# Kernel tuning notes

Measured on AMD Instinct MI355X. Metric: run time of the kernel, lower is better.

Reference implementation:

```python
import jax, jax.numpy as jnp
from jax import lax

D_MODEL = 1024
BATCH = 8
SEQ = 2048
DEPTH = 1
DEC_BATCH = 16
DEC_SEQ = 16
PAST_LEN = 2048

CHUNK = 64
EPS = 1e-6
LRU_WIDTH = 512
LRU_BLOCKS = 8
LRU_BLOCK_DIM = LRU_WIDTH // LRU_BLOCKS
CONV_W = 4
LRU_C = 8.0
N_HEADS = 8
N_KV_HEADS = 2
HEAD_DIM = 64
GQ = N_HEADS // N_KV_HEADS
ATTN_WIDTH = N_HEADS * HEAD_DIM
KV_WIDTH = N_KV_HEADS * HEAD_DIM
WINDOW = 128
WINDOW_CHUNKS = WINDOW // CHUNK
MIX_WIDTH = LRU_WIDTH + ATTN_WIDTH
IN_WIDTH = 2 * LRU_WIDTH + ATTN_WIDTH + 2 * KV_WIDTH
PEER_HEADS = 8
N_KEYS = 128
N_EXPERTS = N_KEYS * N_KEYS
PEER_TOPK = 16
D_QUERY = 256
D_HALF = D_QUERY // 2
PEER_BLOCK = 128


def rmsnorm(x, g):
    xf = x.astype(jnp.float32)
    xf = xf * lax.rsqrt(jnp.mean(xf * xf, axis=-1, keepdims=True) + EPS)
    return xf.astype(x.dtype) * g


def project_inputs(xn, w_in, q_g, k_g):
    B, T, _ = xn.shape
    z = xn @ w_in
    o1 = LRU_WIDTH
    o2 = o1 + LRU_WIDTH
    o3 = o2 + ATTN_WIDTH
    o4 = o3 + KV_WIDTH
    u = z[..., :o1]
    gate = z[..., o1:o2]
    q = rmsnorm(z[..., o2:o3].reshape(B, T, N_HEADS, HEAD_DIM), q_g)
    k = rmsnorm(z[..., o3:o4].reshape(B, T, N_KV_HEADS, HEAD_DIM), k_g)
    v = z[..., o4:].reshape(B, T, N_KV_HEADS, HEAD_DIM)
    return u, gate, q, k, v


def causal_conv(u, buf, w, b):
    T = u.shape[1]
    full = jnp.concatenate([buf, u], axis=1)
    out = b + sum(full[:, j:j + T] * w[j] for j in range(CONV_W))
    return out, full[:, -(CONV_W - 1):]


def rg_lru(xc, h0, wa, ba, wi, bi, lam):
    B, T, _ = xc.shape
    xb = xc.reshape(B, T, LRU_BLOCKS, LRU_BLOCK_DIM)
    r = jax.nn.sigmoid(jnp.einsum('btnd,nde->btne', xb, wa).reshape(B, T, LRU_WIDTH) + ba)
    ig = jax.nn.sigmoid(jnp.einsum('btnd,nde->btne', xb, wi).reshape(B, T, LRU_WIDTH) + bi)
    log_a = -LRU_C * r.astype(jnp.float32) * jax.nn.softplus(-lam.astype(jnp.float32))
    a = jnp.exp(log_a)
    drive = jnp.sqrt(-jnp.expm1(2.0 * log_a)) * (ig * xc).astype(jnp.float32)

    def combine(lhs, rhs):
        return (lhs[0] * rhs[0], rhs[0] * lhs[1] + rhs[1])

    a_cum, h = lax.associative_scan(combine, (a, drive), axis=1)
    h = h + a_cum * h0.astype(jnp.float32)[:, None, :]
    return h.astype(xc.dtype), h[:, -1].astype(h0.dtype)


def recurrent_group(u, gate, conv_buf, h0, conv_w, conv_b, wa, ba, wi, bi, lam):
    xc, new_buf = causal_conv(u, conv_buf, conv_w, conv_b)
    h, h_last = rg_lru(xc, h0, wa, ba, wi, bi, lam)
    return h * jax.nn.gelu(gate), new_buf, h_last


def sink_softmax(s, sink_b):
    m = jnp.maximum(jnp.max(s, axis=-1, keepdims=True), sink_b)
    p = jnp.exp(s - m)
    return p / (jnp.sum(p, axis=-1, keepdims=True) + jnp.exp(sink_b - m))


def attention_prompt(q, k, v, sinks):
    B, S = q.shape[:2]
    NC = S // CHUNK
    KB = (WINDOW_CHUNKS + 1) * CHUNK
    qc = q.reshape(B, NC, CHUNK, N_KV_HEADS, GQ, HEAD_DIM)

    def band(t):
        tc = t.reshape(B, NC, CHUNK, N_KV_HEADS, HEAD_DIM)
        tp = jnp.concatenate([jnp.zeros_like(tc[:, :WINDOW_CHUNKS]), tc], axis=1)
        return jnp.concatenate([tp[:, j:j + NC] for j in range(WINDOW_CHUNKS + 1)], axis=2)

    kb, vb = band(k), band(v)
    key_chunk = jnp.arange(NC)[:, None] - WINDOW_CHUNKS + jnp.arange(KB)[None, :] // CHUNK
    valid = (key_chunk >= 0)[None, :, None, None, None, :]
    s = jnp.einsum('bncgrd,bnkgd->bngrck', qc, kb).astype(jnp.float32) * (HEAD_DIM ** -0.5)
    s = jnp.where(valid, s, -jnp.inf)
    sink_b = sinks.astype(jnp.float32).reshape(N_KV_HEADS, GQ)[None, None, :, :, None, None]
    p = sink_softmax(s, sink_b).astype(v.dtype)
    o = jnp.einsum('bngrck,bnkgd->bncgrd', p, vb).reshape(B, S, ATTN_WIDTH)
    return o, k[:, -WINDOW:], v[:, -WINDOW:]


def attention_sample(q, k, v, cache_k, cache_v, sinks):
    B, T = q.shape[:2]
    kf = jnp.concatenate([cache_k, k], axis=1)
    vf = jnp.concatenate([cache_v, v], axis=1)
    qg = q.reshape(B, T, N_KV_HEADS, GQ, HEAD_DIM)
    s = jnp.einsum('btgrd,bkgd->bgrtk', qg, kf).astype(jnp.float32) * (HEAD_DIM ** -0.5)
    sink_b = sinks.astype(jnp.float32).reshape(N_KV_HEADS, GQ)[None, :, :, None, None]
    p = sink_softmax(s, sink_b).astype(v.dtype)
    o = jnp.einsum('bgrtk,bkgd->btgrd', p, vf).reshape(B, T, ATTN_WIDTH)
    return o, kf[:, -WINDOW:], vf[:, -WINDOW:]


def merge_groups(x, lru_out, attn_out, g_lru, g_attn, w_out):
    cat = jnp.concatenate([rmsnorm(lru_out, g_lru), rmsnorm(attn_out, g_attn)], axis=-1)
    return x + cat @ w_out


def peer(xn, w_query, sub_keys1, sub_keys2, expert_u, expert_v):
    T = xn.shape[0]
    q = (xn @ w_query).reshape(T, PEER_HEADS, 2, D_HALF)
    s1 = jnp.einsum('thd,kd->thk', q[:, :, 0], sub_keys1).astype(jnp.float32)
    s2 = jnp.einsum('thd,kd->thk', q[:, :, 1], sub_keys2).astype(jnp.float32)
    v1, i1 = lax.top_k(s1, PEER_TOPK)
    v2, i2 = lax.top_k(s2, PEER_TOPK)
    cand_s = (v1[..., :, None] + v2[..., None, :]).reshape(T, PEER_HEADS, PEER_TOPK * PEER_TOPK)
    cand_i = (i1[..., :, None] * N_KEYS + i2[..., None, :]).reshape(T, PEER_HEADS, PEER_TOPK * PEER_TOPK)
    top_s, top_pos = lax.top_k(cand_s, PEER_TOPK)
    idx = jnp.take_along_axis(cand_i, top_pos, axis=-1)
    gates = jax.nn.softmax(top_s, axis=-1)
    u = expert_u[idx]
    act = jax.nn.gelu(jnp.einsum('thkd,td->thk', u, xn).astype(jnp.float32))
    return jnp.einsum('thk,thkd->td', (gates * act).astype(xn.dtype), expert_v[idx])


def setup_inputs(seed: int = 0) -> dict:
    key = jax.random.key(seed)
    ks = jax.random.split(key, 32)
    f = jnp.float32
    nrm = lambda k, shape, sc: jax.random.normal(k, shape, f) * sc
    cache_win = min(WINDOW, PAST_LEN)
    a8 = jax.random.uniform(ks[12], (DEPTH, LRU_WIDTH), f, minval=0.9, maxval=0.999)
    a_base = a8 ** (1.0 / LRU_C)
    lam = jnp.log(a_base) - jnp.log1p(-a_base)
    return {
        "x_prompt": nrm(ks[0], (BATCH, SEQ, D_MODEL), 1.0),
        "x_sample": nrm(ks[1], (DEC_BATCH, DEC_SEQ, D_MODEL), 1.0),
        "cache_attn_k": nrm(ks[2], (DEPTH, DEC_BATCH, cache_win, N_KV_HEADS, HEAD_DIM), 1.0),
        "cache_attn_v": nrm(ks[3], (DEPTH, DEC_BATCH, cache_win, N_KV_HEADS, HEAD_DIM), 1.0),
        "state_conv": nrm(ks[4], (DEPTH, DEC_BATCH, CONV_W - 1, LRU_WIDTH), 1.0),
        "state_lru": nrm(ks[5], (DEPTH, DEC_BATCH, LRU_WIDTH), 0.5),
        "ln1_g": 1.0 + nrm(ks[6], (DEPTH, D_MODEL), 0.02),
        "w_in": nrm(ks[7], (DEPTH, D_MODEL, IN_WIDTH), D_MODEL ** -0.5),
        "conv_w": nrm(ks[8], (DEPTH, CONV_W, LRU_WIDTH), CONV_W ** -0.5),
        "conv_b": nrm(ks[9], (DEPTH, LRU_WIDTH), 0.01),
        "lru_wa": nrm(ks[10], (DEPTH, LRU_BLOCKS, LRU_BLOCK_DIM, LRU_BLOCK_DIM), LRU_BLOCK_DIM ** -0.5),
        "lru_ba": nrm(ks[11], (DEPTH, LRU_WIDTH), 0.01),
        "lru_wi": nrm(ks[13], (DEPTH, LRU_BLOCKS, LRU_BLOCK_DIM, LRU_BLOCK_DIM), LRU_BLOCK_DIM ** -0.5),
        "lru_bi": nrm(ks[14], (DEPTH, LRU_WIDTH), 0.01),
        "lru_lambda": lam,
        "q_norm_g": 1.0 + nrm(ks[15], (DEPTH, HEAD_DIM), 0.02),
        "k_norm_g": 1.0 + nrm(ks[16], (DEPTH, HEAD_DIM), 0.02),
        "attn_sinks": nrm(ks[17], (DEPTH, N_HEADS), 0.5),
        "g_lru_out": 1.0 + nrm(ks[18], (DEPTH, LRU_WIDTH), 0.02),
        "g_attn_out": 1.0 + nrm(ks[19], (DEPTH, ATTN_WIDTH), 0.02),
        "w_out": nrm(ks[20], (DEPTH, MIX_WIDTH, D_MODEL), MIX_WIDTH ** -0.5),
        "ln2_g": 1.0 + nrm(ks[21], (DEPTH, D_MODEL), 0.02),
        "peer_w_query": nrm(ks[22], (DEPTH, D_MODEL, PEER_HEADS * D_QUERY), D_MODEL ** -0.5),
        "peer_sub_keys1": nrm(ks[23], (DEPTH, N_KEYS, D_HALF), D_HALF ** -0.5),
        "peer_sub_keys2": nrm(ks[24], (DEPTH, N_KEYS, D_HALF), D_HALF ** -0.5),
        "peer_u": nrm(ks[25], (DEPTH, N_EXPERTS, D_MODEL), D_MODEL ** -0.5),
        "peer_v": nrm(ks[26], (DEPTH, N_EXPERTS, D_MODEL), 0.1),
    }


def reference(x_prompt, x_sample, cache_attn_k, cache_attn_v, state_conv, state_lru,
              ln1_g, w_in, conv_w, conv_b, lru_wa, lru_ba, lru_wi, lru_bi, lru_lambda,
              q_norm_g, k_norm_g, attn_sinks, g_lru_out, g_attn_out, w_out, ln2_g,
              peer_w_query, peer_sub_keys1, peer_sub_keys2, peer_u, peer_v):
    y_p, y_s = x_prompt, x_sample
    Bp, Sp = y_p.shape[:2]
    Bs, Ts = y_s.shape[:2]
    nk_p, nv_p, nc_p, nh_p = [], [], [], []
    nk_s, nv_s, nc_s, nh_s = [], [], [], []
    for l in range(DEPTH):
        lru_args = (conv_w[l], conv_b[l], lru_wa[l], lru_ba[l], lru_wi[l], lru_bi[l], lru_lambda[l])
        peer_args = (peer_w_query[l], peer_sub_keys1[l], peer_sub_keys2[l], peer_u[l], peer_v[l])

        u, gate, q, k, v = project_inputs(rmsnorm(y_p, ln1_g[l]), w_in[l], q_norm_g[l], k_norm_g[l])
        zero_buf = jnp.zeros((Bp, CONV_W - 1, LRU_WIDTH), y_p.dtype)
        zero_h = jnp.zeros((Bp, LRU_WIDTH), y_p.dtype)
        lru_out, cbuf, h_last = recurrent_group(u, gate, zero_buf, zero_h, *lru_args)
        attn_out, kbuf, vbuf = attention_prompt(q, k, v, attn_sinks[l])
        y_p = merge_groups(y_p, lru_out, attn_out, g_lru_out[l], g_attn_out[l], w_out[l])
        xn2 = rmsnorm(y_p, ln2_g[l]).reshape(-1, PEER_BLOCK, D_MODEL)
        ffn = lax.map(lambda blk: peer(blk, *peer_args), xn2)
        y_p = y_p + ffn.reshape(Bp, Sp, D_MODEL)
        nk_p.append(kbuf); nv_p.append(vbuf); nc_p.append(cbuf); nh_p.append(h_last)

        u, gate, q, k, v = project_inputs(rmsnorm(y_s, ln1_g[l]), w_in[l], q_norm_g[l], k_norm_g[l])
        lru_out, cbuf, h_last = recurrent_group(u, gate, state_conv[l], state_lru[l], *lru_args)
        attn_out, kbuf, vbuf = attention_sample(q, k, v, cache_attn_k[l], cache_attn_v[l], attn_sinks[l])
        y_s = merge_groups(y_s, lru_out, attn_out, g_lru_out[l], g_attn_out[l], w_out[l])
        xn2 = rmsnorm(y_s, ln2_g[l]).reshape(Bs * Ts, D_MODEL)
        y_s = y_s + peer(xn2, *peer_args).reshape(Bs, Ts, D_MODEL)
        nk_s.append(kbuf); nv_s.append(vbuf); nc_s.append(cbuf); nh_s.append(h_last)

    return (y_p, y_s,
            jnp.stack(nk_p), jnp.stack(nv_p), jnp.stack(nc_p), jnp.stack(nh_p),
            jnp.stack(nk_s), jnp.stack(nv_s), jnp.stack(nc_s), jnp.stack(nh_s))
```

## Files before the change

### kernel.hip

```cpp
#include <hip/hip_runtime.h>
#include <hip/hip_cooperative_groups.h>
#include <cstdio>
namespace cg = cooperative_groups;

#define DI __device__ __forceinline__
typedef __bf16 bf2_t __attribute__((ext_vector_type(2)));
typedef float fl2_t __attribute__((ext_vector_type(2)));
typedef short bf16x8 __attribute__((ext_vector_type(8)));
typedef float f32x16 __attribute__((ext_vector_type(16)));
typedef unsigned short u16;
typedef unsigned u32x4 __attribute__((ext_vector_type(4)));
#define MFMA32(a, b, c) __builtin_amdgcn_mfma_f32_32x32x16_bf16((a), (b), (c), 0, 0, 0)

constexpr int TP = 16384, TS = 256, TT = 16640;
constexpr float EPS = 1e-6f;
constexpr float USCALE = 512.0f, VSCALE = 64.0f;

constexpr size_t O_Y = 0;
constexpr size_t O_KP = 17039360, O_VP = 17170432, O_CONVP = 17301504, O_LRUP = 17313792;
constexpr size_t O_KS = 17317888, O_VS = 17580032, O_CONVS = 17842176, O_LRUS = 17866752;

constexpr size_t al(size_t x) { return (x + 255) & ~size_t(255); }
constexpr size_t W_WTIN = 0;
constexpr size_t W_WTOUT = W_WTIN + al(1792ull * 1024 * 2);
// ... 288 lines not shown
        } else {
          int ms = m - TP, t = ms & 15;
          if (t >= 13) convdst = p.out + O_CONVS + (size_t)((ms >> 4) * 3 + (t - 13)) * 512;
        }
        u16* ub = (u16*)(ws + W_U) + (size_t)m * 512;
#pragma unroll
        for (int i = 0; i < 2; ++i)
#pragma unroll
          for (int g = 0; g < 4; ++g) {
            int n = ncol0 + i * 32 + 8 * g + 4 * h;
            float v0 = acc[i][j][4 * g] * fscale[j], v1 = acc[i][j][4 * g + 1] * fscale[j],
                  v2 = acc[i][j][4 * g + 2] * fscale[j], v3 = acc[i][j][4 * g + 3] * fscale[j];
            *(uint2*)(ub + n) = make_uint2(pk2(v0, v1), pk2(v2, v3));
            if (convdst) *(float4*)(convdst + n) = make_float4(v0, v1, v2, v3);
          }
      }
    } else if (ncol0 < 1024) {
#pragma unroll
      for (int j = 0; j < 2; ++j) {
        u16* gb = (u16*)(ws + W_GG) + (size_t)m_lane[j] * 512;
#pragma unroll
        for (int i = 0; i < 2; ++i)
#pragma unroll
          for (int g = 0; g < 4; ++g) {
            int n = ncol0 - 512 + i * 32 + 8 * g + 4 * h;
            float v0 = gelu_(acc[i][j][4 * g] * fscale[j]), v1 = gelu_(acc[i][j][4 * g + 1] * fscale[j]),
                  v2 = gelu_(acc[i][j][4 * g + 2] * fscale[j]), v3 = gelu_(acc[i][j][4 * g + 3] * fscale[j]);
            *(uint2*)(gb + n) = make_uint2(pk2(v0, v1), pk2(v2, v3));
          }
      }
    } else if (ncol0 < 1664) {
      const bool isq = ncol0 < 1536;
      const float* gain = isq ? p.q_g : p.k_g;
      const float post = isq ? 0.125f : 1.0f;
#pragma unroll
      for (int j = 0; j < 2; ++j) {
        const int m = m_lane[j];
        float ss = 0.f;
#pragma unroll
        for (int i = 0; i < 2; ++i)
#pragma unroll
          for (int r = 0; r < 16; ++r) {
            float v = acc[i][j][r] * fscale[j];
            ss += v * v;
          }
        ss += __shfl_xor(ss, 32);
        const float sc = fscale[j] * rsqrtf(ss * (1.0f / 64.0f) + EPS) * post;
        u16* dst;
        float* fdst = nullptr;
        int nloc0;
        if (isq) {
          nloc0 = ncol0 - 1024;
          dst = (u16*)(ws + W_Q) + (size_t)m * 512 + nloc0;
        } else {
          nloc0 = ncol0 - 1536;
          if (m < TP) {
            dst = (u16*)(ws + W_KP) + (size_t)m * 128 + nloc0;
            int t = m & 2047;
            if (t >= 1920) fdst = p.out + O_KP + (size_t)((m >> 11) * 128 + (t - 1920)) * 128 + nloc0;
          } else {
            int ms = m - TP, b = ms >> 4, t = ms & 15;
            dst = (u16*)(ws + W_KS) + (size_t)(b * 192 + 128 + t) * 128 + nloc0;
            fdst = p.out + O_KS + (size_t)(b * 128 + 112 + t) * 128 + nloc0;
          }
        }
#pragma unroll
        for (int i = 0; i < 2; ++i)
#pragma unroll
          for (int g = 0; g < 4; ++g) {
            int d = i * 32 + 8 * g + 4 * h;
            const float4 gn = *(const float4*)(gain + d);
            float v0 = acc[i][j][4 * g] * sc * gn.x, v1 = acc[i][j][4 * g + 1] * sc * gn.y,
                  v2 = acc[i][j][4 * g + 2] * sc * gn.z, v3 = acc[i][j][4 * g + 3] * sc * gn.w;
            *(uint2*)(dst + d) = make_uint2(pk2(v0, v1), pk2(v2, v3));
            if (fdst) *(float4*)(fdst + d) = make_float4(v0, v1, v2, v3);
          }
      }
    } else {
#pragma unroll
      for (int j = 0; j < 2; ++j) {
        const int m = m_lane[j];
        u16* vt;
        size_t vstride;
        float* fdst = nullptr;
        const int ch0 = ncol0 - 1664;
        if (m < TP) {
          int b = m >> 11, t = m & 2047;
          vt = (u16*)(ws + W_VTP) + (size_t)b * 128 * 2048 + t;
          vstride = 2048;
          if (t >= 1920) fdst = p.out + O_VP + (size_t)(b * 128 + (t - 1920)) * 128;
        } else {
          int ms = m - TP, b = ms >> 4, t = ms & 15;
          vt = (u16*)(ws + W_VTS) + (size_t)b * 128 * 192 + 128 + t;
          vstride = 192;
          fdst = p.out + O_VS + (size_t)(b * 128 + 112 + t) * 128;
        }
#pragma unroll
        for (int i = 0; i < 2; ++i)
#pragma unroll
          for (int g = 0; g < 4; ++g) {
            int ch = ch0 + i * 32 + 8 * g + 4 * h;
            float v0 = acc[i][j][4 * g] * fscale[j], v1 = acc[i][j][4 * g + 1] * fscale[j],
                  v2 = acc[i][j][4 * g + 2] * fscale[j], v3 = acc[i][j][4 * g + 3] * fscale[j];
            unsigned p01 = pk2(v0, v1), p23 = pk2(v2, v3);
            vt[(size_t)(ch + 0) * vstride] = (u16)(p01 & 0xffffu);
            vt[(size_t)(ch + 1) * vstride] = (u16)(p01 >> 16);
            vt[(size_t)(ch + 2) * vstride] = (u16)(p23 & 0xffffu);
            vt[(size_t)(ch + 3) * vstride] = (u16)(p23 >> 16);
            if (fdst) *(float4*)(fdst + ch) = make_float4(v0, v1, v2, v3);
          }
      }
    }
  } else if (MODE == 2) {
#pragma unroll
    for (int j = 0; j < 2; ++j) {
      const int m = m_lane[j];
      const float* xr = (m < TP) ? (p.x_p + (size_t)m * 1024) : (p.x_s + (size_t)(m - TP) * 1024);
      float* yr = p.out + O_Y + (size_t)m * 1024;
      u16* hb = (u16*)(ws + W_HB) + (size_t)m * 1024;
      float ss = 0.f;
#pragma unroll
      for (int i = 0; i < 2; ++i)
#pragma unroll
        for (int g = 0; g < 4; ++g) {
          int n = ncol0 + i * 32 + 8 * g + 4 * h;
          const float4 xv = *(const float4*)(xr + n);
          float v0 = xv.x + acc[i][j][4 * g] * fscale[j], v1 = xv.y + acc[i][j][4 * g + 1] * fscale[j],
                v2 = xv.z + acc[i][j][4 * g + 2] * fscale[j], v3 = xv.w + acc[i][j][4 * g + 3] * fscale[j];
          *(float4*)(yr + n) = make_float4(v0, v1, v2, v3);
          *(uint2*)(hb + n) = make_uint2(pk2(v0, v1), pk2(v2, v3));
          ss += v0 * v0 + v1 * v1 + v2 * v2 + v3 * v3;
        }
      ss += __shfl_xor(ss, 32);
      if (h == 0) ((float*)(ws + W_SSQ2))[(size_t)m * 16 + nt * 2 + wn] = ss;
    }
  } else {
#pragma unroll
    for (int j = 0; j < 2; ++j) {
      if (nt == 0 && wn == 0 && h == 0) ((float*)(ws + W_RS2))[m_lane[j]] = fscale[j];
      u16* pq = (u16*)(ws + W_PQ) + (size_t)m_lane[j] * 2048;
#pragma unroll
      for (int i = 0; i < 2; ++i)
#pragma unroll
        for (int g = 0; g < 4; ++g) {
          int n = ncol0 + i * 32 + 8 * g + 4 * h;
          float v0 = acc[i][j][4 * g] * fscale[j], v1 = acc[i][j][4 * g + 1] * fscale[j],
                v2 = acc[i][j][4 * g + 2] * fscale[j], v3 = acc[i][j][4 * g + 3] * fscale[j];
          *(uint2*)(pq + n) = make_uint2(pk2(v0, v1), pk2(v2, v3));
        }
    }
  }
}

template <int FINAL>
DI void lru_item(const Params& p, int item, char* smem) {
  char* ws = p.ws;
  const bool samp = item >= 512;
  int b, c, m0, nvalid;
  if (!samp) { b = item >> 6; c = item & 63; m0 = b * 2048 + c * 32; nvalid = 32; }
  else { b = item - 512; c = 0; m0 = TP + b * 16; nvalid = 16; }
  const int tid = threadIdx.x, lane = tid & 63, w = tid >> 6, tl = lane & 31, h = lane >> 5;
  u16* XC = (u16*)smem;
  float* hin = (float*)(smem + 32 * 1040);
  __syncthreads();
  {
    const int ch = 2 * tid;
    const float2 w0 = *(const float2*)(p.conv_w + ch), w1 = *(const float2*)(p.conv_w + 512 + ch),
                 w2 = *(const float2*)(p.conv_w + 1024 + ch), w3 = *(const float2*)(p.conv_w + 1536 + ch),
                 cb = *(const float2*)(p.conv_b + ch);
    float2 r0 = {0.f, 0.f}, r1 = {0.f, 0.f}, r2 = {0.f, 0.f};
    const u16* ub = (const u16*)(ws + W_U);
    if (!samp) {
      if (c > 0) {
        unsigned a0 = *(const unsigned*)(ub + (size_t)(m0 - 3) * 512 + ch), a1 = *(const unsigned*)(ub + (size_t)(m0 - 2) * 512 + ch),
                 a2 = *(const unsigned*)(ub + (size_t)(m0 - 1) * 512 + ch);
        r0 = {bf_lo(a0), bf_hi(a0)}; r1 = {bf_lo(a1), bf_hi(a1)}; r2 = {bf_lo(a2), bf_hi(a2)};
      }
    } else {
      const float* sc = p.state_conv + (size_t)b * 3 * 512 + ch;
      r0 = *(const float2*)(sc); r1 = *(const float2*)(sc + 512); r2 = *(const float2*)(sc + 1024);
    }
#pragma unroll 8
    for (int t = 0; t < 32; ++t) {
      float2 cur = {0.f, 0.f};
      if (t < nvalid) {
        unsigned a = *(const unsigned*)(ub + (size_t)(m0 + t) * 512 + ch);
        cur = {bf_lo(a), bf_hi(a)};
      }
      float x0 = cb.x + w0.x * r0.x + w1.x * r1.x + w2.x * r2.x + w3.x * cur.x;
      float x1 = cb.y + w0.y * r0.y + w1.y * r1.y + w2.y * r2.y + w3.y * cur.y;
      *(unsigned*)(XC + t * 520 + ch) = pk2(x0, x1);
      r0 = r1; r1 = r2; r2 = cur;
    }
    if (FINAL) {
      float2 hh;
      if (samp) hh = *(const float2*)(p.state_lru + (size_t)b * 512 + ch);
      else {
        hh = {0.f, 0.f};
        const float* sA = (const float*)(ws + W_SUMA) + (size_t)(b * 64) * 512 + ch;
        const float* sH = (const float*)(ws + W_SUMH) + (size_t)(b * 64) * 512 + ch;
        int cc = 0;
        for (; cc + 4 <= c; cc += 4) {
          float2 A0 = *(const float2*)(sA + (size_t)(cc + 0) * 512), H0 = *(const float2*)(sH + (size_t)(cc + 0) * 512);
          float2 A1 = *(const float2*)(sA + (size_t)(cc + 1) * 512), H1 = *(const float2*)(sH + (size_t)(cc + 1) * 512);
          float2 A2 = *(const float2*)(sA + (size_t)(cc + 2) * 512), H2 = *(const float2*)(sH + (size_t)(cc + 2) * 512);
          float2 A3 = *(const float2*)(sA + (size_t)(cc + 3) * 512), H3 = *(const float2*)(sH + (size_t)(cc + 3) * 512);
          hh.x = A0.x * hh.x + H0.x; hh.y = A0.y * hh.y + H0.y;
          hh.x = A1.x * hh.x + H1.x; hh.y = A1.y * hh.y + H1.y;
          hh.x = A2.x * hh.x + H2.x; hh.y = A2.y * hh.y + H2.y;
          hh.x = A3.x * hh.x + H3.x; hh.y = A3.y * hh.y + H3.y;
        }
        for (; cc < c; ++cc) {
          float2 A0 = *(const float2*)(sA + (size_t)cc * 512), H0 = *(const float2*)(sH + (size_t)cc * 512);
          hh.x = A0.x * hh.x + H0.x; hh.y = A0.y * hh.y + H0.y;
        }
      }
      hin[ch] = hh.x; hin[ch + 1] = hh.y;
    }
  }
  __syncthreads();
  const u16* WaT = (const u16*)(ws + W_WAT);
  const u16* WiT = (const u16*)(ws + W_WIT);
  const float* c8 = (const float*)(ws + W_C8);
  const int m = m0 + tl;
  const bool valid = tl < nvalid;
  float ssq = 0.f;
#pragma unroll 1
  for (int nbk = 0; nbk < 2; ++nbk) {
    const int n = 2 * w + nbk;
    f32x16 accA[2], accI[2];
#pragma unroll
    for (int i = 0; i < 2; ++i)
#pragma unroll
      for (int r = 0; r < 16; ++r) { accA[i][r] = 0.f; accI[i][r] = 0.f; }
#pragma unroll
    for (int kk = 0; kk < 4; ++kk) {
      const bf16x8 bx = *(const bf16x8*)((const char*)XC + tl * 1040 + (n * 64 + kk * 16 + h * 8) * 2);
#pragma unroll
      for (int i = 0; i < 2; ++i) {
        const bf16x8 aa = *(const bf16x8*)(WaT + (size_t)(n * 64 + i * 32 + tl) * 64 + kk * 16 + h * 8);
        const bf16x8 ai = *(const bf16x8*)(WiT + (size_t)(n * 64 + i * 32 + tl) * 64 + kk * 16 + h * 8);
        accA[i] = MFMA32(aa, bx, accA[i]);
        accI[i] = MFMA32(ai, bx, accI[i]);
      }
    }
#pragma unroll
    for (int i = 0; i < 2; ++i)
#pragma unroll
      for (int g = 0; g < 4; ++g) {
        const int ch = n * 64 + i * 32 + 8 * g + 4 * h;
        const float4 ba4 = *(const float4*)(p.lru_ba + ch), bi4 = *(const float4*)(p.lru_bi + ch), c84 = *(const float4*)(c8 + ch);
        const float bav[4] = {ba4.x, ba4.y, ba4.z, ba4.w}, biv[4] = {bi4.x, bi4.y, bi4.z, bi4.w}, c8v[4] = {c84.x, c84.y, c84.z, c84.w};
        const uint2 xcp = *(const uint2*)(XC + tl * 520 + ch);
        const float xcv[4] = {bf_lo(xcp.x), bf_hi(xcp.x), bf_lo(xcp.y), bf_hi(xcp.y)};
        float hv[4];
#pragma unroll
        for (int q = 0; q < 4; ++q) {
          const int r = 4 * g + q;
          float rr = sigmoidf_(accA[i][r] + bav[q]);
          float ii = sigmoidf_(accI[i][r] + biv[q]);
          float la = c8v[q] * rr;
          float A = __expf(la);
          float x2 = 2.0f * la;
          float em = -x2 * (1.0f + x2 * (0.5f + x2 * (0.16666667f + x2 * (0.041666668f + x2 * (0.0083333333f + x2 * 0.0013888889f)))));
          float H = sqrtf(fmaxf(em, 0.f)) * ii * xcv[q];
#pragma unroll
          for (int dlt = 1; dlt < 32; dlt <<= 1) {
            float Ap = __shfl_up(A, dlt, 32), Hp = __shfl_up(H, dlt, 32);
            if (tl >= dlt) { H = A * Hp + H; A = A * Ap; }
          }
          if (!FINAL) {
            if (tl == 31) {
              ((float*)(ws + W_SUMA))[(size_t)(b * 64 + c) * 512 + ch + q] = A;
              ((float*)(ws + W_SUMH))[(size_t)(b * 64 + c) * 512 + ch + q] = H;
            }
          } else {
            hv[q] = H + A * hin[ch + q];
          }
        }
        if (FINAL) {
          if (tl == nvalid - 1 && (samp || c == 63)) {
            float* dst = p.out + (samp ? O_LRUS : O_LRUP) + (size_t)b * 512 + ch;
            *(float4*)dst = make_float4(hv[0], hv[1], hv[2], hv[3]);
          }
          if (valid) {
            const uint2 gp = *(const uint2*)((const u16*)(ws + W_GG) + (size_t)m * 512 + ch);
            float o0 = hv[0] * bf_lo(gp.x), o1 = hv[1] * bf_hi(gp.x), o2 = hv[2] * bf_lo(gp.y), o3 = hv[3] * bf_hi(gp.y);
            ssq += o0 * o0 + o1 * o1 + o2 * o2 + o3 * o3;
            *(uint2*)((u16*)(ws + W_CAT) + (size_t)m * 1024 + ch) = make_uint2(pk2(o0, o1), pk2(o2, o3));
          }
        }
      }
  }
  if (FINAL) {
    ssq += __shfl_xor(ssq, 32);
    if (valid && h == 0) ((float*)(ws + W_SSQL))[(size_t)m * 4 + w] = ssq;
  }
}

DI void attn_item(const Params& p, int item, char* smem) {
  char* ws = p.ws;
  const int tid = threadIdx.x, lane = tid & 63, w = tid >> 6, tl = lane & 31, h = lane >> 5;
  const bool samp = item >= 512;
  int b, c, g;
  const u16* Kb; const u16* Vt; int vstride, kc_lo, kc_hi, nkeys, mq0; bool qvalid;
  if (!samp) {
    b = item >> 6; c = (item >> 1) & 31; g = item & 1;
    Kb = (const u16*)(ws + W_KP) + (size_t)b * 2048 * 128;
    Vt = (const u16*)(ws + W_VTP) + (size_t)b * 128 * 2048;
    vstride = 2048; kc_lo = (c >= 2) ? c - 2 : 0; kc_hi = c; nkeys = 1 << 30;
    mq0 = b * 2048 + c * 64 + tl; qvalid = true;
  } else {
    int it = item - 512; b = it >> 1; g = it & 1; c = 0;
    Kb = (const u16*)(ws + W_KS) + (size_t)b * 192 * 128;
    Vt = (const u16*)(ws + W_VTS) + (size_t)b * 128 * 192;
    vstride = 192; kc_lo = 0; kc_hi = 2; nkeys = 144;
    mq0 = TP + b * 16 + (tl & 15); qvalid = tl < 16;
  }
  const int hq = g * 4 + w;
  const float sink = p.sinks[hq];
  char* sV = smem;
  const int nj = samp ? 1 : 2;
#pragma unroll 1
  for (int j = 0; j < nj; ++j) {
    const int mqj = mq0 + j * 32;
    bf16x8 bq[4];
#pragma unroll
    for (int kk = 0; kk < 4; ++kk)
      bq[kk] = *(const bf16x8*)((const u16*)(ws + W_Q) + (size_t)mqj * 512 + hq * 64 + kk * 16 + h * 8);
    float mrun = sink, lrun = 1.f;
    f32x16 O[2];
#pragma unroll
    for (int i = 0; i < 2; ++i)
#pragma unroll
      for (int r = 0; r < 16; ++r) O[i][r] = 0.f;
#pragma unroll 1
    for (int kc = kc_lo; kc <= kc_hi; ++kc) {
      __syncthreads();
#pragma unroll
      for (int i = 0; i < 2; ++i) {
        int idx = tid + 256 * i, d = idx >> 3, part = idx & 7;
        *(u32x4*)(sV + d * 144 + part * 16) = *(const u32x4*)(Vt + (size_t)(g * 64 + d) * vstride + kc * 64 + part * 8);
      }
      f32x16 S[2];
#pragma unroll
      for (int i = 0; i < 2; ++i)
#pragma unroll
        for (int r = 0; r < 16; ++r) S[i][r] = 0.f;
#pragma unroll
      for (int kk = 0; kk < 4; ++kk)
#pragma unroll
        for (int kt = 0; kt < 2; ++kt) {
          const bf16x8 ak = *(const bf16x8*)(Kb + (size_t)(kc * 64 + kt * 32 + tl) * 128 + g * 64 + kk * 16 + h * 8);
          S[kt] = MFMA32(ak, bq[kk], S[kt]);
        }
      if (samp) {
#pragma unroll
        for (int kt = 0; kt < 2; ++kt)
#pragma unroll
          for (int r = 0; r < 16; ++r) {
            int key = kc * 64 + kt * 32 + crow(r, h);
            if (key >= nkeys) S[kt][r] = -INFINITY;
          }
      }
      {
        float mx = -INFINITY;
#pragma unroll
        for (int kt = 0; kt < 2; ++kt)
#pragma unroll
          for (int r = 0; r < 16; ++r) mx = fmaxf(mx, S[kt][r]);
        mx = fmaxf(mx, __shfl_xor(mx, 32));
        const float mnew = fmaxf(mrun, mx);
        const float alpha = __expf(mrun - mnew);
        float ps = 0.f;
#pragma unroll
        for (int kt = 0; kt < 2; ++kt)
#pragma unroll
          for (int r = 0; r < 16; ++r) {
            float pv = __expf(S[kt][r] - mnew);
            S[kt][r] = pv;
            ps += pv;
          }
        ps += __shfl_xor(ps, 32);
        lrun = lrun * alpha + ps;
        mrun = mnew;
#pragma unroll
        for (int dt = 0; dt < 2; ++dt)
#pragma unroll
          for (int r = 0; r < 16; ++r) O[dt][r] *= alpha;
      }
      __syncthreads();
#pragma unroll
      for (int kt = 0; kt < 2; ++kt)
#pragma unroll
        for (int s2 = 0; s2 < 2; ++s2) {
          u32x4 pp;
          pp[0] = pk2(S[kt][8 * s2 + 0], S[kt][8 * s2 + 1]);
          pp[1] = pk2(S[kt][8 * s2 + 2], S[kt][8 * s2 + 3]);
          pp[2] = pk2(S[kt][8 * s2 + 4], S[kt][8 * s2 + 5]);
          pp[3] = pk2(S[kt][8 * s2 + 6], S[kt][8 * s2 + 7]);
          const bf16x8 bp = __builtin_bit_cast(bf16x8, pp);
#pragma unroll
          for (int dt = 0; dt < 2; ++dt) {
            const int d = dt * 32 + tl;
            const uint2 lo = *(const uint2*)(sV + d * 144 + (kt * 32 + 16 * s2 + 4 * h) * 2);
            const uint2 hi = *(const uint2*)(sV + d * 144 + (kt * 32 + 16 * s2 + 8 + 4 * h) * 2);
            u32x4 av4;
            av4[0] = lo.x; av4[1] = lo.y; av4[2] = hi.x; av4[3] = hi.y;
            O[dt] = MFMA32(__builtin_bit_cast(bf16x8, av4), bp, O[dt]);
          }
        }
    }
    const float inv = 1.0f / lrun;
    float ss = 0.f;
    u16* dst = (u16*)(ws + W_CAT) + (size_t)mqj * 1024 + 512 + hq * 64;
#pragma unroll
    for (int dt = 0; dt < 2; ++dt)
#pragma unroll
      for (int g4 = 0; g4 < 4; ++g4) {
        int d = dt * 32 + 8 * g4 + 4 * h;
        float v0 = O[dt][4 * g4] * inv, v1 = O[dt][4 * g4 + 1] * inv, v2 = O[dt][4 * g4 + 2] * inv, v3 = O[dt][4 * g4 + 3] * inv;
        ss += v0 * v0 + v1 * v1 + v2 * v2 + v3 * v3;
        if (qvalid) *(uint2*)(dst + d) = make_uint2(pk2(v0, v1), pk2(v2, v3));
      }
    ss += __shfl_xor(ss, 32);
    if (qvalid && h == 0) ((float*)(ws + W_SSQA))[(size_t)mqj * 8 + hq] = ss;
  }
}

DI unsigned f2ord(float f) { unsigned u = __float_as_uint(f); return u ^ ((unsigned)((int)u >> 31) | 0x80000000u); }
DI float ord2f(unsigned u) { return __uint_as_float((u & 0x80000000u) ? (u ^ 0x80000000u) : ~u); }
DI void cas_desc(unsigned& a, unsigned& b) { unsigned mx = a > b ? a : b, mn = a > b ? b : a; a = mx; b = mn; }
DI void sort16_desc(unsigned (&v)[16]) {
#pragma unroll
  for (int k = 2; k <= 16; k <<= 1)
#pragma unroll
    for (int j = k >> 1; j > 0; j >>= 1)
#pragma unroll
      for (int i = 0; i < 16; ++i) {
        int l = i ^ j;
        if (l > i) {
          if ((i & k) == 0) cas_desc(v[i], v[l]); else cas_desc(v[l], v[i]);
        }
      }
}
DI void merge16_desc(unsigned (&v)[16]) {
#pragma unroll
  for (int j = 8; j > 0; j >>= 1)
#pragma unroll
    for (int i = 0; i < 16; ++i) {
      int l = i ^ j;
      if (l > i) cas_desc(v[i], v[l]);
    }
}
DI void merge_top16(unsigned (&a)[16], unsigned (&b)[16]) {
#pragma unroll
  for (int i = 0; i < 16; ++i) a[i] = a[i] > b[15 - i] ? a[i] : b[15 - i];
  merge16_desc(a);
}

struct CandTab { int i[64]; int j[64]; int n; };
constexpr CandTab make_tab() {
  CandTab t{};
  int n = 0;
  for (int i = 0; i < 16; ++i)
    for (int j = 0; j < 16; ++j)
      if ((i + 1) * (j + 1) <= 16) { t.i[n] = i; t.j[n] = j; ++n; }
  t.n = n;
  return t;
}

DI void route_item(const Params& p, int item, char* smem) {
  char* ws = p.ws;
  const int tid = threadIdx.x, lane = tid & 63, w = tid >> 6, tl = lane & 31, h = lane >> 5;
  const int tt = item >> 3, hd = item & 7;
  const int m0 = tt * 64;
  const int half = w >> 1, tq = w & 1;
  const int m = m0 + tq * 32 + tl;
  unsigned* L = (unsigned*)smem;
  __syncthreads();
  {
    const u16* Kb = (const u16*)(ws + (half ? W_K2B : W_K1B));
    const u16* pq = (const u16*)(ws + W_PQ) + (size_t)m * 2048 + hd * 256 + half * 128;
    f32x16 acc[4];
#pragma unroll
    for (int kt = 0; kt < 4; ++kt)
#pragma unroll
      for (int r = 0; r < 16; ++r) acc[kt][r] = 0.f;
#pragma unroll
    for (int kk = 0; kk < 8; ++kk) {
      const bf16x8 bqv = *(const bf16x8*)(pq + kk * 16 + h * 8);
#pragma unroll
      for (int kt = 0; kt < 4; ++kt) {
        const bf16x8 ak = *(const bf16x8*)(Kb + (size_t)(kt * 32 + tl) * 128 + kk * 16 + h * 8);
        acc[kt] = MFMA32(ak, bqv, acc[kt]);
      }
    }
    unsigned top[16], tmp[16];
#pragma unroll
    for (int r = 0; r < 16; ++r) top[r] = (f2ord(acc[0][r]) & ~127u) | (unsigned)(127 - (0 * 32 + crow(r, h)));
    sort16_desc(top);
#pragma unroll
    for (int kt = 1; kt < 4; ++kt) {
#pragma unroll
      for (int r = 0; r < 16; ++r) tmp[r] = (f2ord(acc[kt][r]) & ~127u) | (unsigned)(127 - (kt * 32 + crow(r, h)));
      sort16_desc(tmp);
      merge_top16(top, tmp);
    }
#pragma unroll
    for (int i = 0; i < 16; ++i) tmp[i] = __shfl_xor(top[i], 32);
    merge_top16(top, tmp);
    if (h == 0) {
      uint4* dst = (uint4*)(L + (half * 64 + tq * 32 + tl) * 16);
      dst[0] = make_uint4(top[0], top[1], top[2], top[3]);
      dst[1] = make_uint4(top[4], top[5], top[6], top[7]);
      dst[2] = make_uint4(top[8], top[9], top[10], top[11]);
      dst[3] = make_uint4(top[12], top[13], top[14], top[15]);
    }
  }
  __syncthreads();
  if (tid < 64) {
    constexpr CandTab CT = make_tab();
    const int tok = tid;
    unsigned l1[16], l2[16];
    {
      const uint4* s1 = (const uint4*)(L + tok * 16);
      const uint4* s2 = (const uint4*)(L + (64 + tok) * 16);
#pragma unroll
      for (int q = 0; q < 4; ++q) {
        uint4 a = s1[q], b = s2[q];
        l1[4 * q] = a.x; l1[4 * q + 1] = a.y; l1[4 * q + 2] = a.z; l1[4 * q + 3] = a.w;
        l2[4 * q] = b.x; l2[4 * q + 1] = b.y; l2[4 * q + 2] = b.z; l2[4 * q + 3] = b.w;
      }
    }
    float f1[16], f2[16];
#pragma unroll
    for (int i = 0; i < 16; ++i) { f1[i] = ord2f(l1[i] & ~127u); f2[i] = ord2f(l2[i] & ~127u); }
    unsigned top[16], tmp[16];
#pragma unroll
    for (int grp = 0; grp < 4; ++grp) {
#pragma unroll
      for (int q = 0; q < 16; ++q) {
        const int cidx = grp * 16 + q;
        unsigned key = 0;
        if (cidx < CT.n) {
          const int ci = CT.i[cidx], cj = CT.j[cidx];
          key = (f2ord(f1[ci] + f2[cj]) & ~255u) | (unsigned)(255 - (ci * 16 + cj));
        }
        if (grp == 0) top[q] = key; else tmp[q] = key;
      }
      if (grp == 0) sort16_desc(top);
      else { sort16_desc(tmp); merge_top16(top, tmp); }
    }
    float sv[16]; int ex[16];
    float smax = -INFINITY;
#pragma unroll
    for (int q = 0; q < 16; ++q) {
      const int code = 255 - (int)(top[q] & 255u);
      const int ci = code >> 4, cj = code & 15;
      const unsigned a = L[tok * 16 + ci], bb = L[(64 + tok) * 16 + cj];
      const int i1 = 127 - (int)(a & 127u), i2 = 127 - (int)(bb & 127u);
      sv[q] = ord2f(a & ~127u) + ord2f(bb & ~127u);
      ex[q] = i1 * 128 + i2;
      smax = fmaxf(smax, sv[q]);
    }
    float sum = 0.f;
#pragma unroll
    for (int q = 0; q < 16; ++q) { sv[q] = __expf(sv[q] - smax); sum += sv[q]; }
    const float inv = 1.0f / sum;
    const int mm = m0 + tok;
    int4* di = (int4*)((int*)(ws + W_SIDX) + (size_t)mm * 128 + hd * 16);
    float4* dg = (float4*)((float*)(ws + W_SGATE) + (size_t)mm * 128 + hd * 16);
#pragma unroll
    for (int q = 0; q < 4; ++q) {
      di[q] = make_int4(ex[4 * q], ex[4 * q + 1], ex[4 * q + 2], ex[4 * q + 3]);
      dg[q] = make_float4(sv[4 * q] * inv, sv[4 * q + 1] * inv, sv[4 * q + 2] * inv, sv[4 * q + 3] * inv);
    }
  }
}

DI void peer_u_phase(const Params& p) {
  char* ws = p.ws;
  const int lane = threadIdx.x & 63, w = threadIdx.x >> 6, g = lane >> 3, li = lane & 7;
  const int v = blockIdx.x & 7, bx = blockIdx.x >> 3, nbx = (gridDim.x - v + 7) >> 3;
  const int gwx = bx * 4 + w, nwx = nbx * 4;
  const char* Us = ws + W_UB + (size_t)v * 16384 * 128 + li * 16;
  const int* sidx = (const int*)(ws + W_SIDX) + g * 16;
  int4 ix[4];
  u32x4 hq0, hq1;
  int m = gwx;
  if (m < TT) {
#pragma unroll
    for (int q = 0; q < 4; ++q) ix[q] = ((const int4*)(sidx + (size_t)m * 128))[q];
    const u32x4* hp = (const u32x4*)(ws + W_HB + (size_t)m * 2048 + v * 256 + li * 32);
    hq0 = hp[0]; hq1 = hp[1];
  }
  for (; m < TT; m += nwx) {
    const int idx[16] = {ix[0].x, ix[0].y, ix[0].z, ix[0].w, ix[1].x, ix[1].y, ix[1].z, ix[1].w,
                         ix[2].x, ix[2].y, ix[2].z, ix[2].w, ix[3].x, ix[3].y, ix[3].z, ix[3].w};
    u32x4 rows[16];
#pragma unroll
    for (int s2 = 0; s2 < 16; ++s2) rows[s2] = *(const u32x4*)(Us + (size_t)idx[s2] * 128);
    fl2_t hv[8];
    hv[0] = {bf_lo(hq0[0]), bf_hi(hq0[0])}; hv[1] = {bf_lo(hq0[1]), bf_hi(hq0[1])};
    hv[2] = {bf_lo(hq0[2]), bf_hi(hq0[2])}; hv[3] = {bf_lo(hq0[3]), bf_hi(hq0[3])};
    hv[4] = {bf_lo(hq1[0]), bf_hi(hq1[0])}; hv[5] = {bf_lo(hq1[1]), bf_hi(hq1[1])};
    hv[6] = {bf_lo(hq1[2]), bf_hi(hq1[2])}; hv[7] = {bf_lo(hq1[3]), bf_hi(hq1[3])};
    const int mn = m + nwx;
    if (mn < TT) {
#pragma unroll
      for (int q = 0; q < 4; ++q) ix[q] = ((const int4*)(sidx + (size_t)mn * 128))[q];
      const u32x4* hp = (const u32x4*)(ws + W_HB + (size_t)mn * 2048 + v * 256 + li * 32);
      hq0 = hp[0]; hq1 = hp[1];
    }
    float ps[16];
#pragma unroll
    for (int s2 = 0; s2 < 16; ++s2) {
      fl2_t acc = {0.f, 0.f};
#pragma unroll
      for (int d = 0; d < 4; ++d) {
        const fl2_t lo = __builtin_amdgcn_cvt_pk_f32_fp8((int)rows[s2][d], false);
        const fl2_t hi = __builtin_amdgcn_cvt_pk_f32_fp8((int)rows[s2][d], true);
        acc = __builtin_elementwise_fma(lo, hv[2 * d], acc);
        acc = __builtin_elementwise_fma(hi, hv[2 * d + 1], acc);
      }
      ps[s2] = acc.x + acc.y;
    }
#pragma unroll
    for (int st = 0; st < 3; ++st) {
      const int bit = 4 >> st, half = 8 >> st;
      const bool upper = (li & bit) != 0;
#pragma unroll
      for (int i = 0; i < half; ++i) {
        const float send = upper ? ps[i] : ps[i + half];
        const float keep = upper ? ps[i + half] : ps[i];
        ps[i] = keep + __shfl_xor(send, bit);
      }
    }
    const int sl = ((li >> 2) & 1) * 8 + ((li >> 1) & 1) * 4 + (li & 1) * 2;
    *(float2*)((float*)(ws + W_PART) + ((size_t)m * 8 + v) * 128 + g * 16 + sl) = make_float2(ps[0], ps[1]);
  }
}

DI void peer_combine(const Params& p) {
  char* ws = p.ws;
  const size_t gt = (size_t)blockIdx.x * 256 + threadIdx.x, gstride = (size_t)gridDim.x * 256;
  for (size_t i = gt; i < (size_t)TT * 128; i += gstride) {
    const size_t m = i >> 7, sl = i & 127;
    const float* pp = (const float*)(ws + W_PART) + m * 1024 + sl;
    float d = 0.f;
#pragma unroll
    for (int v = 0; v < 8; ++v) d += pp[v * 128];
    const float rs2 = ((const float*)(ws + W_RS2))[m];
    const float gate = ((const float*)(ws + W_SGATE))[i];
    ((float*)(ws + W_WTS))[i] = gelu_(d * rs2 * (1.0f / USCALE)) * gate * (1.0f / VSCALE);
  }
}

DI void peer_v_phase(const Params& p) {
  char* ws = p.ws;
  const int lane = threadIdx.x & 63, w = threadIdx.x >> 6, g = lane >> 3, li = lane & 7;
  const int v = blockIdx.x & 7, bx = blockIdx.x >> 3, nbx = (gridDim.x - v + 7) >> 3;
  const int gwx = bx * 4 + w, nwx = nbx * 4;
  const char* Vs = ws + W_VB + (size_t)v * 16384 * 128 + li * 16;
  const int* sidx = (const int*)(ws + W_SIDX) + g * 16;
  const float* wts = (const float*)(ws + W_WTS) + g * 16;
  int4 ix[4];
  float4 wx[4];
  int m = gwx;
  if (m < TT) {
#pragma unroll
    for (int q = 0; q < 4; ++q) { ix[q] = ((const int4*)(sidx + (size_t)m * 128))[q]; wx[q] = ((const float4*)(wts + (size_t)m * 128))[q]; }
  }
  for (; m < TT; m += nwx) {
    const int idx[16] = {ix[0].x, ix[0].y, ix[0].z, ix[0].w, ix[1].x, ix[1].y, ix[1].z, ix[1].w,
                         ix[2].x, ix[2].y, ix[2].z, ix[2].w, ix[3].x, ix[3].y, ix[3].z, ix[3].w};
    const float wt[16] = {wx[0].x, wx[0].y, wx[0].z, wx[0].w, wx[1].x, wx[1].y, wx[1].z, wx[1].w,
                          wx[2].x, wx[2].y, wx[2].z, wx[2].w, wx[3].x, wx[3].y, wx[3].z, wx[3].w};
    u32x4 rows[16];
#pragma unroll
    for (int s2 = 0; s2 < 16; ++s2) rows[s2] = *(const u32x4*)(Vs + (size_t)idx[s2] * 128);
    const int mn = m + nwx;
    if (mn < TT) {
#pragma unroll
      for (int q = 0; q < 4; ++q) { ix[q] = ((const int4*)(sidx + (size_t)mn * 128))[q]; wx[q] = ((const float4*)(wts + (size_t)mn * 128))[q]; }
    }
    fl2_t acc[8];
#pragma unroll
    for (int q = 0; q < 8; ++q) acc[q] = {0.f, 0.f};
#pragma unroll
    for (int s2 = 0; s2 < 16; ++s2) {
      const fl2_t ww = {wt[s2], wt[s2]};
#pragma unroll
      for (int d = 0; d < 4; ++d) {
        const fl2_t lo = __builtin_amdgcn_cvt_pk_f32_fp8((int)rows[s2][d], false);
        const fl2_t hi = __builtin_amdgcn_cvt_pk_f32_fp8((int)rows[s2][d], true);
        acc[2 * d] = __builtin_elementwise_fma(lo, ww, acc[2 * d]);
        acc[2 * d + 1] = __builtin_elementwise_fma(hi, ww, acc[2 * d + 1]);
      }
    }
    float ps[16];
#pragma unroll
    for (int q = 0; q < 8; ++q) { ps[2 * q] = acc[q].x; ps[2 * q + 1] = acc[q].y; }
#pragma unroll
    for (int st = 0; st < 3; ++st) {
      const int bit = 32 >> st, half = 8 >> st;
      const bool upper = (lane & bit) != 0;
#pragma unroll
      for (int i = 0; i < half; ++i) {
        const float send = upper ? ps[i] : ps[i + half];
        const float keep = upper ? ps[i + half] : ps[i];
        ps[i] = keep + __shfl_xor(send, bit);
      }
    }
    const int cl = ((g >> 2) & 1) * 8 + ((g >> 1) & 1) * 4 + (g & 1) * 2;
    float2* yp = (float2*)(p.out + O_Y + (size_t)m * 1024 + v * 128 + li * 16 + cl);
    float2 yv = *yp;
    yv.x += ps[0]; yv.y += ps[1];
    *yp = yv;
  }
}

#define XB_TMO      128
#define XB_XCNT(j)  (256  + 64 * (j))
#define XB_XSUB(j)  (1280 + 64 * (j))
#define XB_XGEN(j)  (2304 + 64 * (j))
#define XB_TOP      3328
#define XB_TOPGEN   3392
#define XCD_BAR_WORDS 3456
#define XB_SPIN_CAP (1u << 18)
#define LAS __attribute__((address_space(3)))
DI unsigned xb_ld(unsigned* p) { return __hip_atomic_load(p, __ATOMIC_RELAXED, __HIP_MEMORY_SCOPE_AGENT); }
DI unsigned xb_add(unsigned* p, unsigned v) { return __hip_atomic_fetch_add(p, v, __ATOMIC_RELAXED, __HIP_MEMORY_SCOPE_AGENT); }
DI unsigned xb_xcc_id() { return (unsigned)__builtin_amdgcn_s_getreg((3 << 11) | 20) & 0xFu; }
#define XB_SPIN(cond, bar) do { unsigned _sp = 0; while (cond) { __builtin_amdgcn_s_sleep(1); \
    if ((++_sp & 255u) == 0u) { if (xb_ld(&(bar)[XB_TMO])) break; if (_sp > XB_SPIN_CAP) { atomicAdd(&(bar)[XB_TMO], 1u); break; } } } } while (0)
struct XcdBarrier { unsigned* bar; unsigned x; volatile LAS unsigned* st; };
DI XcdBarrier xcd_barrier_post(unsigned* bar, volatile LAS unsigned* st) {
  XcdBarrier b; b.bar = bar; b.x = xb_xcc_id(); b.st = st;
  if (threadIdx.x == 0) (void)xb_add(&bar[XB_XCNT(b.x)], 1u);
  return b;
}
DI void xcd_barrier_complete(unsigned* bar, unsigned x, unsigned& nloc, unsigned& nx) {
  const unsigned G = gridDim.x * gridDim.y * gridDim.z;
  unsigned sum, cnt, mine, sp = 0u;
  for (;;) {
    sum = 0u; cnt = 0u; mine = 0u;
#pragma unroll
    for (unsigned j = 0; j < 16; ++j) { const unsigned c = xb_ld(&bar[XB_XCNT(j)]); sum += c; cnt += (c > 0u) ? 1u : 0u; mine = (j == x) ? c : mine; }
    if (sum == G) break;
    __builtin_amdgcn_s_sleep(1);
    if ((++sp & 255u) == 0u) { if (xb_ld(&bar[XB_TMO])) break; if (sp > XB_SPIN_CAP) { atomicAdd(&bar[XB_TMO], 1u); break; } }
  }
  nloc = mine > 0u ? mine : 1u; nx = cnt > 0u ? cnt : 1u;
}
DI void xcd_barrier(const XcdBarrier& b) {
  asm volatile("s_waitcnt vmcnt(0)" ::: "memory");
  __syncthreads();
  if (threadIdx.x == 0) {
    unsigned* bar = b.bar;
    __builtin_amdgcn_s_waitcnt(0);
    unsigned nloc = b.st[0], nx = b.st[1];
    if (nloc == 0u) { xcd_barrier_complete(bar, b.x, nloc, nx); b.st[0] = nloc; b.st[1] = nx; }
    const unsigned old = xb_add(&bar[XB_XSUB(b.x)], 1u);
    const unsigned gen = old / nloc;
    if (old + 1u == (gen + 1u) * nloc) {
      __builtin_amdgcn_fence(__ATOMIC_RELEASE, "agent");
      asm volatile("s_waitcnt vmcnt(0)" ::: "memory");
      const unsigned og = xb_add(&bar[XB_TOP], 1u);
      const unsigned tg = og / nx;
      if (og + 1u == (tg + 1u) * nx) xb_add(&bar[XB_TOPGEN], 1u);
      else XB_SPIN(xb_ld(&bar[XB_TOPGEN]) == tg, bar);
      __builtin_amdgcn_fence(__ATOMIC_ACQUIRE, "agent");
      xb_add(&bar[XB_XGEN(b.x)], 1u);
      asm volatile("s_waitcnt vmcnt(0)" ::: "memory");
    } else {
      XB_SPIN(xb_ld(&bar[XB_XGEN(b.x)]) == gen, bar);
      __builtin_amdgcn_fence(__ATOMIC_ACQUIRE, "agent");
      asm volatile("s_waitcnt vmcnt(0)" ::: "memory");
    }
  }
  __syncthreads();
}

__global__ void __launch_bounds__(256, 2) hymba_mega(Params p) {
  __shared__ __attribute__((aligned(16))) char smem[36864];
  __shared__ uint4 xb_words;
  cg::grid_group grid = cg::this_grid();
  const int nb = gridDim.x, bid = blockIdx.x;
  if (threadIdx.x == 0) xb_words = make_uint4(0u, 0u, 0u, 0u);
  __syncthreads();
  XcdBarrier xb = xcd_barrier_post((unsigned*)(p.ws + W_BAR), (volatile LAS unsigned*)&xb_words);
  if (p.out == nullptr) grid.sync();
  phase0(p, smem);
  xcd_barrier(xb);
  for (int t = bid; t < 130 * 14; t += nb) gemm_tile<1>(p, t / 14, t % 14, smem);
  xcd_barrier(xb);
  for (int it = bid; it < 512; it += nb) lru_item<0>(p, it, smem);
  xcd_barrier(xb);
  for (int it = bid; it < 528 + 544; it += nb) {
    if (it < 528) lru_item<1>(p, it, smem);
    else attn_item(p, it - 528, smem);
  }
  xcd_barrier(xb);
  for (int t = bid; t < 130 * 8; t += nb) gemm_tile<2>(p, t >> 3, t & 7, smem);
  xcd_barrier(xb);
  for (int t = bid; t < 130 * 16; t += nb) gemm_tile<3>(p, t >> 4, t & 15, smem);
  xcd_barrier(xb);
  for (int it = bid; it < 260 * 8; it += nb) route_item(p, it, smem);
  xcd_barrier(xb);
  peer_u_phase(p);
  xcd_barrier(xb);
  peer_combine(p);
  xcd_barrier(xb);
  peer_v_phase(p);
}

extern "C" void kernel_launch(void* const* d_in, const int* in_sizes, int n_in, void* d_out, int out_size, void* d_ws,
                              size_t ws_size, hipStream_t stream) {
  static int grid_blocks = 0;
  if (!grid_blocks) {
    int dev = 0, cus = 0, per_cu = 0;
    (void)hipGetDevice(&dev);
    (void)hipDeviceGetAttribute(&cus, hipDeviceAttributeMultiprocessorCount, dev);
    (void)hipOccupancyMaxActiveBlocksPerMultiprocessor(&per_cu, hymba_mega, 256, 0);
    if (per_cu > 2) per_cu = 2;
    if (per_cu < 1) per_cu = 1;
    grid_blocks = cus * per_cu;
  }
  if (ws_size < W_END) fprintf(stderr, "workspace too small: %zu < %zu\n", ws_size, (size_t)W_END);
  Params p{};
  const float** pp = (const float**)&p;
  for (int i = 0; i < 27; ++i) pp[i] = (const float*)d_in[i];
  p.out = (float*)d_out;
  p.ws = (char*)d_ws;
  (void)hipMemsetAsync((char*)d_ws + W_BAR, 0, XCD_BAR_WORDS * 4, stream);
  void* args[] = {&p};
  hipError_t e = hipLaunchCooperativeKernel((void*)hymba_mega, dim3(grid_blocks), dim3(256), args, 0, stream);
  if (e != hipSuccess) fprintf(stderr, "cooperative launch failed: %s (grid %d)\n", hipGetErrorString(e), grid_blocks);
}
```

Before: 1.027 ms.

## Stage attention K/V once in LDS, use DPP scan, batch conv loads

The attention item now loads all K and V chunks for its window into shared memory once, up front, and reuses them for both query sub-tiles. This replaces per-chunk V staging and direct global K reads, and removes the per-chunk barriers. The RG-LRU prefix scan swaps shuffle-up steps for DPP row-shift and row-broadcast operations, and the conv loads are hoisted into a fully unrolled register array. The route loop unroll is reduced, and shared memory grows to 53 KB, which may limit occupancy and raises register pressure.

Measured after the change: 999.2 us. 1.03x faster.

```diff
diff --git a/kernel.hip b/kernel.hip
--- a/kernel.hip
+++ b/kernel.hip
@@ -464,6 +464,10 @@
   }
 }
 
+#define SCAN_STEP(CTRL) { \
+    const float Ap = __uint_as_float(__builtin_amdgcn_update_dpp(0x3f800000u, __float_as_uint(A), CTRL, 0xF, 0xF, false)); \
+    const float Hp = __uint_as_float(__builtin_amdgcn_update_dpp(0u, __float_as_uint(H), CTRL, 0xF, 0xF, false)); \
+    H = A * Hp + H; A = A * Ap; }
 template <int FINAL>
 DI void lru_item(const Params& p, int item, char* smem) {
   char* ws = p.ws;
@@ -492,13 +496,12 @@
       const float* sc = p.state_conv + (size_t)b * 3 * 512 + ch;
       r0 = *(const float2*)(sc); r1 = *(const float2*)(sc + 512); r2 = *(const float2*)(sc + 1024);
     }
-#pragma unroll 8
+    unsigned uraw[32];
+#pragma unroll
+    for (int t = 0; t < 32; ++t) uraw[t] = (t < nvalid) ? *(const unsigned*)(ub + (size_t)(m0 + t) * 512 + ch) : 0u;
+#pragma unroll
     for (int t = 0; t < 32; ++t) {
-      float2 cur = {0.f, 0.f};
-      if (t < nvalid) {
-        unsigned a = *(const unsigned*)(ub + (size_t)(m0 + t) * 512 + ch);
-        cur = {bf_lo(a), bf_hi(a)};
-      }
+      float2 cur = {bf_lo(uraw[t]), bf_hi(uraw[t])};
       float x0 = cb.x + w0.x * r0.x + w1.x * r1.x + w2.x * r2.x + w3.x * cur.x;
       float x1 = cb.y + w0.y * r0.y + w1.y * r1.y + w2.y * r2.y + w3.y * cur.y;
       *(unsigned*)(XC + t * 520 + ch) = pk2(x0, x1);
@@ -576,10 +579,11 @@
           float x2 = 2.0f * la;
           float em = -x2 * (1.0f + x2 * (0.5f + x2 * (0.16666667f + x2 * (0.041666668f + x2 * (0.0083333333f + x2 * 0.0013888889f)))));
           float H = sqrtf(fmaxf(em, 0.f)) * ii * xcv[q];
-#pragma unroll
-          for (int dlt = 1; dlt < 32; dlt <<= 1) {
-            float Ap = __shfl_up(A, dlt, 32), Hp = __shfl_up(H, dlt, 32);
-            if (tl >= dlt) { H = A * Hp + H; A = A * Ap; }
+          SCAN_STEP(0x111) SCAN_STEP(0x112) SCAN_STEP(0x114) SCAN_STEP(0x118)
+          {
+            const float Ap = __uint_as_float(__builtin_amdgcn_update_dpp(0x3f800000u, __float_as_uint(A), 0x142, 0xA, 0xF, false));
+            const float Hp = __uint_as_float(__builtin_amdgcn_update_dpp(0u, __float_as_uint(H), 0x142, 0xA, 0xF, false));
+            H = A * Hp + H; A = A * Ap;
           }
           if (!FINAL) {
             if (tl == 31) {
@@ -631,15 +635,41 @@
   }
   const int hq = g * 4 + w;
   const float sink = p.sinks[hq];
-  char* sV = smem;
+  char* sK = smem;
+  char* sV = smem + 192 * 144;
+  const int nch = kc_hi - kc_lo + 1;
   const int nj = samp ? 1 : 2;
-#pragma unroll 1
-  for (int j = 0; j < nj; ++j) {
+  bf16x8 bq[2][4];
+#pragma unroll
+  for (int j = 0; j < 2; ++j)
+#pragma unroll
+    for (int kk = 0; kk < 4; ++kk)
+      bq[j][kk] = *(const bf16x8*)((const u16*)(ws + W_Q) + (size_t)(mq0 + (samp ? 0 : j * 32)) * 512 + hq * 64 + kk * 16 + h * 8);
+  __syncthreads();
+  {
+    u32x4 kr[6], vr[6];
+#pragma unroll
+    for (int i = 0; i < 6; ++i) {
+      const int idx = tid + 256 * i;
+      const int key = idx >> 3, part = idx & 7;
+      if (key < nch * 64) kr[i] = *(const u32x4*)(Kb + (size_t)(kc_lo * 64 + key) * 128 + g * 64 + part * 8);
+      const int d = idx / 24, pv = idx % 24;
+      if (pv < nch * 8) vr[i] = *(const u32x4*)(Vt + (size_t)(g * 64 + d) * vstride + kc_lo * 64 + pv * 8);
+    }
+#pragma unroll
+    for (int i = 0; i < 6; ++i) {
+      const int idx = tid + 256 * i;
+      const int key = idx >> 3, part = idx & 7;
+      if (key < nch * 64) *(u32x4*)(sK + key * 144 + part * 16) = kr[i];
+      const int d = idx / 24, pv = idx % 24;
+      if (pv < nch * 8) *(u32x4*)(sV + d * 400 + pv * 16) = vr[i];
+    }
+  }
+  __syncthreads();
+#pragma unroll
+  for (int j = 0; j < 2; ++j) {
+    if (j < nj) {
     const int mqj = mq0 + j * 32;
-    bf16x8 bq[4];
-#pragma unroll
-    for (int kk = 0; kk < 4; ++kk)
-      bq[kk] = *(const bf16x8*)((const u16*)(ws + W_Q) + (size_t)mqj * 512 + hq * 64 + kk * 16 + h * 8);
     float mrun = sink, lrun = 1.f;
     f32x16 O[2];
 #pragma unroll
@@ -647,13 +677,7 @@
 #pragma unroll
       for (int r = 0; r < 16; ++r) O[i][r] = 0.f;
 #pragma unroll 1
-    for (int kc = kc_lo; kc <= kc_hi; ++kc) {
-      __syncthreads();
-#pragma unroll
-      for (int i = 0; i < 2; ++i) {
-        int idx = tid + 256 * i, d = idx >> 3, part = idx & 7;
-        *(u32x4*)(sV + d * 144 + part * 16) = *(const u32x4*)(Vt + (size_t)(g * 64 + d) * vstride + kc * 64 + part * 8);
-      }
+    for (int kc = 0; kc < nch; ++kc) {
       f32x16 S[2];
 #pragma unroll
       for (int i = 0; i < 2; ++i)
@@ -663,8 +687,8 @@
       for (int kk = 0; kk < 4; ++kk)
 #pragma unroll
         for (int kt = 0; kt < 2; ++kt) {
-          const bf16x8 ak = *(const bf16x8*)(Kb + (size_t)(kc * 64 + kt * 32 + tl) * 128 + g * 64 + kk * 16 + h * 8);
-          S[kt] = MFMA32(ak, bq[kk], S[kt]);
+          const bf16x8 ak = *(const bf16x8*)(sK + (kc * 64 + kt * 32 + tl) * 144 + kk * 32 + h * 16);
+          S[kt] = MFMA32(ak, bq[j][kk], S[kt]);
         }
       if (samp) {
 #pragma unroll
@@ -701,7 +725,6 @@
 #pragma unroll
           for (int r = 0; r < 16; ++r) O[dt][r] *= alpha;
       }
-      __syncthreads();
 #pragma unroll
       for (int kt = 0; kt < 2; ++kt)
 #pragma unroll
@@ -715,8 +738,8 @@
 #pragma unroll
           for (int dt = 0; dt < 2; ++dt) {
             const int d = dt * 32 + tl;
-            const uint2 lo = *(const uint2*)(sV + d * 144 + (kt * 32 + 16 * s2 + 4 * h) * 2);
-            const uint2 hi = *(const uint2*)(sV + d * 144 + (kt * 32 + 16 * s2 + 8 + 4 * h) * 2);
+            const uint2 lo = *(const uint2*)(sV + d * 400 + (kc * 64 + kt * 32 + 16 * s2 + 4 * h) * 2);
+            const uint2 hi = *(const uint2*)(sV + d * 400 + (kc * 64 + kt * 32 + 16 * s2 + 8 + 4 * h) * 2);
             u32x4 av4;
             av4[0] = lo.x; av4[1] = lo.y; av4[2] = hi.x; av4[3] = hi.y;
             O[dt] = MFMA32(__builtin_bit_cast(bf16x8, av4), bp, O[dt]);
@@ -737,6 +760,7 @@
       }
     ss += __shfl_xor(ss, 32);
     if (qvalid && h == 0) ((float*)(ws + W_SSQA))[(size_t)mqj * 8 + hq] = ss;
+    }
   }
 }
 
@@ -799,7 +823,7 @@
     for (int kt = 0; kt < 4; ++kt)
 #pragma unroll
       for (int r = 0; r < 16; ++r) acc[kt][r] = 0.f;
-#pragma unroll
+#pragma unroll 2
     for (int kk = 0; kk < 8; ++kk) {
       const bf16x8 bqv = *(const bf16x8*)(pq + kk * 16 + h * 8);
 #pragma unroll
@@ -1096,7 +1120,7 @@
 }
 
 __global__ void __launch_bounds__(256, 2) hymba_mega(Params p) {
-  __shared__ __attribute__((aligned(16))) char smem[36864];
+  __shared__ __attribute__((aligned(16))) char smem[53248];
   __shared__ uint4 xb_words;
   cg::grid_group grid = cg::this_grid();
   const int nb = gridDim.x, bid = blockIdx.x;
```
